# Kernel optimization log

Measured on AMD Instinct MI355X. Metric: run time of the kernel, lower is better.

## Reference

```python
"""One inference step (DEPTH layers) of a hybrid decoder with parallel gated branches.

Each layer: h = RMSNorm(x); ONE combined input projection of h whose columns are
partitioned into
  branch A (chunked gMLP spatial gating, 8 head groups of 128 channels):
      u_a, v_a (gMLP halves, GELU), gate_a (SiLU gate path)
  branch B (short gated convolution, 8 channel groups of 128 channels):
      c_b (pre-conv gate C), b_b (post-conv gate B), h_b (W_in x), gate_b (SiLU gate path)
  merge gates m_a, m_b (per-channel sigmoid gates, D_MODEL wide, one per branch).
Branch A: s = W_s(group) @ LN(v_a) + b within 128-position chunks (causal lower-
triangular W_s), y_a = u_a * s * silu(gate_a).
Branch B: y_b = b_b * conv3_causal(c_b * h_b) * silu(gate_b).
Merge: m = sig(m_a) * (y_a @ W_a2d) + sig(m_b) * (y_b @ W_b2d); x += m @ W_o.
Per-layer embedding: x += sigmoid(RMSNorm(x) @ W_pg) * (p[i] @ W_pp).
Final RMSNorm.

Inputs:
  x_prompt   (BATCH, SEQ, D_MODEL)            positions 0..SEQ-1
  x_sample   (DEC_BATCH, DEC_SEQ, D_MODEL)     positions PAST_LEN..PAST_LEN+DEC_SEQ-1
  state_conv (DEPTH, DEC_BATCH, CONV_W-1, W_B) last 2 conv-input rows of each running sequence
  p_prompt   (DEPTH, BATCH, SEQ, P_DIM), p_sample (DEPTH, DEC_BATCH, DEC_SEQ, P_DIM)
  weights (leading DEPTH axis) and final_norm_g (D_MODEL,)
Outputs (tuple):
  y_prompt          (BATCH, SEQ, D_MODEL)
  y_sample          (DEC_BATCH, DEC_SEQ, D_MODEL)
  conv_state_prompt (DEPTH, BATCH, CONV_W-1, W_B)      last 2 conv-input rows of the prompts
  conv_state_sample (DEPTH, DEC_BATCH, CONV_W-1, W_B)  updated conv buffers of the samples
  v_rows_prompt     (DEPTH, BATCH, R_P, W_A)   normalised v rows of the prompt's current (last) chunk,
                                               R_P = SEQ - CHUNK*floor((SEQ-1)/CHUNK)
  v_rows_sample     (DEPTH, DEC_BATCH, DEC_SEQ, W_A) normalised v rows of the new chunk started at PAST_LEN
"""
import jax, jax.numpy as jnp
from jax import lax
import numpy as np

D_MODEL = 1024
BATCH = 8
SEQ = 2048
DEPTH = 1
DEC_BATCH = 128
DEC_SEQ = 4

CHUNK = 128
H_A = 8
W_A = D_MODEL
DH_A = W_A // H_A
W_B = D_MODEL
CONV_W = 3
P_DIM = 256
EPS = 1e-6
LN_EPS = 1e-5
SPLIT_WIDTHS = [W_A, W_A, W_A, W_B, W_B, W_B, W_B, D_MODEL, D_MODEL]
SPLIT_IDX = [int(i) for i in np.cumsum(SPLIT_WIDTHS)[:-1]]
IN_COLS = int(sum(SPLIT_WIDTHS))


def rms_norm(x, g):
    xf = x.astype(jnp.float32)
    y = xf * lax.rsqrt(jnp.mean(xf * xf, axis=-1, keepdims=True) + EPS)
    return (y * g.astype(jnp.float32)).astype(x.dtype)


def layer_norm(x, g, b):
    xf = x.astype(jnp.float32)
    mu = jnp.mean(xf, axis=-1, keepdims=True)
    var = jnp.mean(jnp.square(xf - mu), axis=-1, keepdims=True)
    y = (xf - mu) * lax.rsqrt(var + LN_EPS)
    return (y * g.astype(jnp.float32) + b.astype(jnp.float32)).astype(x.dtype)


def chunk_spatial_mix(v, w_s, b_s):
    """v: (B, L, W_A); w_s: (H_A, CHUNK, CHUNK); b_s: (H_A, CHUNK).
    Chunks start at position 0 of v (chunk-aligned); causal within each chunk."""
    bsz, L, _ = v.shape
    n = -(-L // CHUNK)
    pad = n * CHUNK - L
    vp = jnp.pad(v, ((0, 0), (0, pad), (0, 0))).reshape(bsz, n, CHUNK, H_A, DH_A)
    mask = jnp.tril(jnp.ones((CHUNK, CHUNK), dtype=bool))
    w = jnp.where(mask[None], w_s, jnp.zeros_like(w_s))
    s = jnp.einsum('hts,bnshd->bnthd', w, vp) + jnp.transpose(b_s)[None, None, :, :, None]
    return s.reshape(bsz, n * CHUNK, W_A)[:, :L]


def causal_conv(u, state, conv_w):
    """u: (B, L, W_B); state: (B, CONV_W-1, W_B) previous inputs; conv_w: (CONV_W, W_B)."""
    L = u.shape[1]
    full = jnp.concatenate([state.astype(u.dtype), u], axis=1)
    y = conv_w[0] * full[:, 0:L]
    for k in range(1, CONV_W):
        y = y + conv_w[k] * full[:, k:k + L]
    return y, full[:, -(CONV_W - 1):]


def mixer_layer(x, p, conv_state, norm_g, w_in, ln_v_g, ln_v_b, w_s, b_s, conv_w,
                w_a_out, w_b_out, w_o, pe_norm_g, w_pe_gate, w_pe_proj):
    h = rms_norm(x, norm_g)
    z = jnp.einsum('bld,de->ble', h, w_in)
    u_a, v_a, gate_a, c_b, b_b, h_b, gate_b, m_a, m_b = jnp.split(z, SPLIT_IDX, axis=-1)
    u_a = jax.nn.gelu(u_a)
    v_a = layer_norm(jax.nn.gelu(v_a), ln_v_g, ln_v_b)
    s = chunk_spatial_mix(v_a, w_s, b_s)
    y_a = u_a * s * jax.nn.silu(gate_a)
    conv_out, new_conv = causal_conv(c_b * h_b, conv_state, conv_w)
    y_b = b_b * conv_out * jax.nn.silu(gate_b)
    merged = (jax.nn.sigmoid(m_a) * jnp.einsum('blw,wd->bld', y_a, w_a_out)
              + jax.nn.sigmoid(m_b) * jnp.einsum('blw,wd->bld', y_b, w_b_out))
    x = x + jnp.einsum('bld,de->ble', merged, w_o)
    pe_gate = jax.nn.sigmoid(jnp.einsum('bld,de->ble', rms_norm(x, pe_norm_g), w_pe_gate))
    x = x + pe_gate * jnp.einsum('blp,pd->bld', p, w_pe_proj)
    L = v_a.shape[1]
    start = ((L - 1) // CHUNK) * CHUNK
    return x, new_conv, v_a[:, start:]


def setup_inputs(seed: int = 0) -> dict:
    key = jax.random.key(seed)
    ks = jax.random.split(key, 20)
    f32 = jnp.float32
    nrm = lambda k, shape, scale: jax.random.normal(k, shape, f32) * scale
    return {
        "x_prompt": nrm(ks[0], (BATCH, SEQ, D_MODEL), 1.0),
        "x_sample": nrm(ks[1], (DEC_BATCH, DEC_SEQ, D_MODEL), 1.0),
        "state_conv": nrm(ks[2], (DEPTH, DEC_BATCH, CONV_W - 1, W_B), 0.5),
        "p_prompt": nrm(ks[3], (DEPTH, BATCH, SEQ, P_DIM), 1.0),
        "p_sample": nrm(ks[4], (DEPTH, DEC_BATCH, DEC_SEQ, P_DIM), 1.0),
        "norm_g": 1.0 + nrm(ks[5], (DEPTH, D_MODEL), 0.1),
        "w_in": nrm(ks[6], (DEPTH, D_MODEL, IN_COLS), D_MODEL ** -0.5),
        "ln_v_g": 1.0 + nrm(ks[7], (DEPTH, W_A), 0.1),
        "ln_v_b": nrm(ks[8], (DEPTH, W_A), 0.02),
        "w_s": nrm(ks[9], (DEPTH, H_A, CHUNK, CHUNK), 0.5 * CHUNK ** -0.5),
        "b_s": 1.0 + nrm(ks[10], (DEPTH, H_A, CHUNK), 0.1),
        "conv_w": nrm(ks[11], (DEPTH, CONV_W, W_B), CONV_W ** -0.5),
        "w_a_out": nrm(ks[12], (DEPTH, W_A, D_MODEL), W_A ** -0.5),
        "w_b_out": nrm(ks[13], (DEPTH, W_B, D_MODEL), W_B ** -0.5),
        "w_o": nrm(ks[14], (DEPTH, D_MODEL, D_MODEL), D_MODEL ** -0.5),
        "pe_norm_g": 1.0 + nrm(ks[15], (DEPTH, D_MODEL), 0.1),
        "w_pe_gate": nrm(ks[16], (DEPTH, D_MODEL, D_MODEL), D_MODEL ** -0.5),
        "w_pe_proj": nrm(ks[17], (DEPTH, P_DIM, D_MODEL), P_DIM ** -0.5),
        "final_norm_g": 1.0 + nrm(ks[18], (D_MODEL,), 0.1),
    }


def reference(x_prompt, x_sample, state_conv, p_prompt, p_sample, norm_g, w_in, ln_v_g,
              ln_v_b, w_s, b_s, conv_w, w_a_out, w_b_out, w_o, pe_norm_g, w_pe_gate,
              w_pe_proj, final_norm_g):
    xp, xs = x_prompt, x_sample
    conv_p_list, conv_s_list, v_p_list, v_s_list = [], [], [], []
    zero_state = jnp.zeros((x_prompt.shape[0], CONV_W - 1, W_B), x_prompt.dtype)
    for i in range(DEPTH):
        params = (norm_g[i], w_in[i], ln_v_g[i], ln_v_b[i], w_s[i], b_s[i], conv_w[i],
                  w_a_out[i], w_b_out[i], w_o[i], pe_norm_g[i], w_pe_gate[i], w_pe_proj[i])
        xp, cp, vp = mixer_layer(xp, p_prompt[i], zero_state, *params)
        xs, cs, vs = mixer_layer(xs, p_sample[i], state_conv[i], *params)
        conv_p_list.append(cp)
        conv_s_list.append(cs)
        v_p_list.append(vp)
        v_s_list.append(vs)
    y_prompt = rms_norm(xp, final_norm_g)
    y_sample = rms_norm(xs, final_norm_g)
    conv_state_prompt = jnp.stack(conv_p_list)
    conv_state_sample = jnp.stack(conv_s_list)
    v_rows_prompt = jnp.stack(v_p_list)
    v_rows_sample = jnp.stack(v_s_list)
    return (y_prompt, y_sample, conv_state_prompt, conv_state_sample, v_rows_prompt, v_rows_sample)
```

## Files before the change

kernel.hip:

```cpp
#include <hip/hip_runtime.h>
#include <hip/hip_cooperative_groups.h>
#include <cstdio>
#include <cstdint>
namespace cg = cooperative_groups;

#ifndef MK_N_LAUNCHES
#define MK_N_LAUNCHES 1
#endif

#ifndef MK_REPEAT
#define MK_REPEAT -1
#endif
#define LAS __attribute__((address_space(3)))
typedef unsigned short bf16_t;
typedef short bf16x8 __attribute__((ext_vector_type(8)));
typedef float f32x4 __attribute__((ext_vector_type(4)));
typedef float f32x2 __attribute__((ext_vector_type(2)));
typedef unsigned u32x4 __attribute__((ext_vector_type(4)));
typedef unsigned u32x2 __attribute__((ext_vector_type(2)));
typedef short v4i16_t __attribute__((ext_vector_type(4)));

constexpr int D = 1024, NPROMPT = 8 * 2048, NSAMPLE = 128 * 4, M = NPROMPT + NSAMPLE;
constexpr int NIN = 9 * 1024, PD = 256, NPM = M / 256;
constexpr float EPS = 1e-6f, LN_EPS = 1e-5f;
constexpr size_t O_YP = 0, O_YS = (size_t)NPROMPT * D, O_CP = (size_t)M * D, O_CS = O_CP + 8 * 2 * 1024, O_VP = O_CS + 128 * 2 * 1024, O_VS = O_VP + 8 * 128 * 1024;
constexpr size_t U = (size_t)M * D * 2;
constexpr size_t WS_W1 = 0;
constexpr size_t WS_W2 = WS_W1 + (size_t)NIN * D * 2;
constexpr size_t WS_W3 = WS_W2 + (size_t)2048 * D * 2;
constexpr size_t WS_W4 = WS_W3 + (size_t)D * D * 2;
constexpr size_t WS_W5 = WS_W4 + (size_t)D * D * 2;
constexpr size_t WS_WS = WS_W5 + (size_t)D * PD * 2;
constexpr size_t WS_PB = WS_WS + (size_t)8 * 128 * 128 * 2;
constexpr size_t WS_VST = WS_PB + (size_t)M * PD * 2;
constexpr size_t WS_ST1 = WS_VST + (size_t)M * 16 * 8;
constexpr size_t WS_ST2 = WS_ST1 + (size_t)M * 16 * 4;
constexpr size_t WS_INV = WS_ST2 + (size_t)M * 16 * 4;
constexpr size_t WS_S0 = WS_INV + 131072;
constexpr size_t WS_SMB = WS_S0 + 6 * U;
constexpr size_t WS_CTL = WS_SMB + 6 * 1048576;
constexpr size_t CTL_BYTES = 65536;
constexpr int CW_CNT = 4096;
constexpr size_t WS_END = WS_CTL + CTL_BYTES;
static_assert(WS_END <= 268435456ull, "workspace map exceeds 256 MiB");
static_assert(WS_S0 % 256 == 0 && WS_PB % 256 == 0 && WS_VST % 256 == 0, "alignment");

__device__ __forceinline__ unsigned cvt_pk_bf16(float lo, float hi) { unsigned r; asm volatile("v_cvt_pk_bf16_f32 %0, %1, %2" : "=v"(r) : "v"(lo), "v"(hi)); return r; }
__device__ __forceinline__ unsigned f2bf(float f) { unsigned u = __builtin_bit_cast(unsigned, f); return (u + 0x7fffu + ((u >> 16) & 1u)) >> 16; }
__device__ __forceinline__ float bflo(unsigned w) { return __builtin_bit_cast(float, w << 16); }
__device__ __forceinline__ float bfhi(unsigned w) { return __builtin_bit_cast(float, w & 0xffff0000u); }
__device__ __forceinline__ float fsigmoid(float x) { return __builtin_amdgcn_rcpf(1.0f + __builtin_amdgcn_exp2f(-1.4426950409f * x)); }
__device__ __forceinline__ float fsilu(float x) { return x * fsigmoid(x); }
__device__ __forceinline__ float fgelu(float x) { const float u = x * (1.5957691216f + 0.0713548163f * x * x); return x * fsigmoid(u); }
__device__ __forceinline__ float wave_sum(float v) {
#pragma unroll
    for (int o = 1; o < 64; o <<= 1) v += __shfl_xor(v, o);
    return v;
}
__device__ __forceinline__ unsigned q8(float v) { return (unsigned)(v * 255.0f + 0.5f); }
__device__ __forceinline__ unsigned pack4_u8(float a, float b, float c, float d) { return q8(a) | (q8(b) << 8) | (q8(c) << 16) | (q8(d) << 24); }
#define UNPACK8_U8(V_, F_) do { F_[0] = (float)((V_)[0] & 255u); F_[1] = (float)(((V_)[0] >> 8) & 255u); F_[2] = (float)(((V_)[0] >> 16) & 255u); F_[3] = (float)((V_)[0] >> 24); \
                                F_[4] = (float)((V_)[1] & 255u); F_[5] = (float)(((V_)[1] >> 8) & 255u); F_[6] = (float)(((V_)[1] >> 16) & 255u); F_[7] = (float)((V_)[1] >> 24); } while (0)
#define UNPACK8(V_, F_) do { F_[0] = bflo((V_)[0]); F_[1] = bfhi((V_)[0]); F_[2] = bflo((V_)[1]); F_[3] = bfhi((V_)[1]); F_[4] = bflo((V_)[2]); F_[5] = bfhi((V_)[2]); F_[6] = bflo((V_)[3]); F_[7] = bfhi((V_)[3]); } while (0)

namespace pg8 {
constexpr int BM = 256, BK = 64, HALF = 128, HTB = HALF * BK * 2, STAGE_BYTES = 8 * HTB, NXCD = 8, WGM = 8;
__host__ __device__ __forceinline__ int lds_byte(int r, int c) { const int st = (r >> 4) * 2 + (c >> 5), rr = r & 15, cc = c & 31, ob = rr * 64 + cc * 2; return st * 1024 + (ob ^ (((ob >> 9) & 1) << 5)); }
__host__ __device__ __forceinline__ void stage_rc(int b, int& R, int& C) { const int st = b / 1024, sb = b % 1024, swz = sb ^ (((sb >> 9) & 1) << 5); R = (st >> 1) * 16 + swz / 64; C = (st & 1) * 32 + (swz % 64) / 2; }
__host__ __device__ __forceinline__ int perm32(int rho) { const int n = rho >> 4, i = rho & 15; return 8 * (i >> 2) + 4 * n + (i & 3); }

struct Unit { int pm, pn, rm, rn, half; };
struct Gemm { const bf16_t* A; const bf16_t* Bt; int M, N, K; };

struct StaticOrder {
    int nM, nN, nwg, G, c;
    __host__ __device__ void init(int M_, int N_, int G_, int c_) { nM = M_ / BM; nN = N_ / BM; nwg = nM * nN; G = G_; c = c_; }
    __host__ __device__ bool next(int i, Unit& u) const {
        const long L = (long)i * G + c; if (L >= nwg) return false;
        int wgid = (int)L; { const int q = nwg / NXCD, r = nwg % NXCD, xcd = wgid % NXCD, off = wgid / NXCD; wgid = (xcd < r ? xcd * (q + 1) : r * (q + 1) + (xcd - r) * q) + off; }
        const int nig = WGM * nN, gid = wgid / nig, fm = gid * WGM, gsz = (nM - fm) < WGM ? (nM - fm) : WGM;
        u.pm = fm + ((wgid % nig) % gsz); u.pn = (wgid % nig) / gsz; u.rm = u.pm; u.rn = u.pn; u.half = 0; return true;
    }
    __device__ __forceinline__ void a_ready(const Unit&) const {}
    __device__ __forceinline__ void done(const Unit&) const {}
};
struct PairOrder {
    StaticOrder so; int dM, dN;
    __host__ __device__ void init(int M_, int N_, int G_, int c_, int Mstack) { so.init(M_, N_, G_, c_); dM = Mstack / BM; dN = N_ / BM; }
    __host__ __device__ bool next(int i, Unit& u) const {
        Unit t; if (!so.next(i >> 1, t)) return false;
        const int h = i & 1; u.rm = t.pm; u.rn = t.pn; u.half = h; u.pm = t.pm + h * dM; u.pn = t.pn + h * dN; return true;
    }
    __device__ __forceinline__ void a_ready(const Unit&) const {}
    __device__ __forceinline__ void done(const Unit&) const {}
};
// ... 317 lines not shown
#pragma unroll
                    for (int i = 0; i < 4; ++i) { o[i] = acc[ai][bj][m][0][i]; o[4 + i] = acc[ai][bj][m][1][i]; }
                    *(u32x4*)(O + (size_t)(row0 + ai * 128 + m * 16) * 1024 + col0 + bj * 128) = PACK8(o);
                }
        return false;
    }
};

struct Epi3 {
    static constexpr bool PERM = true;
    const bf16_t* XBn; const float* inv; bf16_t* X1b; float* st1;
    __device__ __forceinline__ void init(f32x4 (&acc)[2][2][4][2], const Unit& u, int wr, int wc, int fr, int fq) const {
        const int row0 = u.rm * 256 + wr * 64 + fr, col0 = u.rn * 256 + wc * 32 + 8 * fq;
        u32x4 xw[2][4][2]; float iv[2][4];
#pragma unroll
        for (int ai = 0; ai < 2; ++ai)
#pragma unroll
            for (int m = 0; m < 4; ++m) {
                iv[ai][m] = inv[row0 + ai * 128 + m * 16];
#pragma unroll
                for (int bj = 0; bj < 2; ++bj) xw[ai][m][bj] = __builtin_nontemporal_load((const u32x4*)(XBn + (size_t)(row0 + ai * 128 + m * 16) * 1024 + col0 + bj * 128));
            }
#pragma unroll
        for (int ai = 0; ai < 2; ++ai)
#pragma unroll
            for (int m = 0; m < 4; ++m)
#pragma unroll
                for (int bj = 0; bj < 2; ++bj) {
                    float xv[8]; UNPACK8(xw[ai][m][bj], xv);
                    acc[ai][bj][m][0] = (f32x4){xv[0], xv[1], xv[2], xv[3]} * iv[ai][m]; acc[ai][bj][m][1] = (f32x4){xv[4], xv[5], xv[6], xv[7]} * iv[ai][m];
                }
    }
    __device__ __forceinline__ bool operator()(f32x4 (&acc)[2][2][4][2], const Unit& u, int wr, int wc, int fr, int fq) const {
        const int row0 = u.rm * 256 + wr * 64 + fr, col0 = u.rn * 256 + wc * 32 + 8 * fq;
#pragma unroll
        for (int ai = 0; ai < 2; ++ai)
#pragma unroll
            for (int m = 0; m < 4; ++m) {
                const int row = row0 + ai * 128 + m * 16;
                float ss = 0.f;
#pragma unroll
                for (int bj = 0; bj < 2; ++bj) {
                    const f32x4 v0 = acc[ai][bj][m][0], v1 = acc[ai][bj][m][1];
                    *(u32x4*)(X1b + (size_t)row * 1024 + col0 + bj * 128) = (u32x4){cvt_pk_bf16(v0[0], v0[1]), cvt_pk_bf16(v0[2], v0[3]), cvt_pk_bf16(v1[0], v1[1]), cvt_pk_bf16(v1[2], v1[3])};
                    ss += (v0[0] * v0[0] + v0[1] * v0[1]) + (v0[2] * v0[2] + v0[3] * v0[3]) + (v1[0] * v1[0] + v1[1] * v1[1]) + (v1[2] * v1[2] + v1[3] * v1[3]);
                }
                ss += __shfl_xor(ss, 16); ss += __shfl_xor(ss, 32);
                if (fq == 0) st1[(size_t)row * 16 + u.rn * 4 + wc] = ss;
            }
        return false;
    }
};

__device__ __forceinline__ void wait_count(unsigned* p, unsigned want) {
    for (unsigned sp = 0; sp < (1u << 20); ++sp) {
        if ((unsigned)__builtin_amdgcn_readfirstlane(__hip_atomic_load(p, __ATOMIC_RELAXED, __HIP_MEMORY_SCOPE_AGENT)) >= want) break;
        __builtin_amdgcn_s_sleep(4);
    }
    __builtin_amdgcn_fence(__ATOMIC_ACQUIRE, "agent");
}
struct Epi4 {
    static constexpr bool PERM = true;
    EPI_ZERO_INIT
    const bf16_t* X1b; const bf16_t* PB; const float* st1; float* out; float* st2; unsigned* cnt; const float* fg; LAS unsigned char* lds;
    __device__ __forceinline__ bool operator()(f32x4 (&acc)[2][2][4][2], const Unit& u, int wr, int wc, int fr, int fq) const {
        const int row0 = u.rm * 256 + wr * 64 + fr, col0 = u.rn * 256 + wc * 32 + 8 * fq;
        const int tidq = (wr * 4 + wc) * 64 + fq * 16 + fr;
        LAS float* Pw = (LAS float*)(lds + 132096);
        LAS float* Sr = Pw + 1024;
#pragma unroll
        for (int ai = 0; ai < 2; ++ai)
#pragma unroll
            for (int mp = 0; mp < 2; ++mp) {
                u32x4 xw[2][2], pw[2][2]; f32x4 p4[2];
#pragma unroll
                for (int mm = 0; mm < 2; ++mm) {
                    const int row = row0 + ai * 128 + (2 * mp + mm) * 16;
                    p4[mm] = *(const f32x4*)(st1 + (size_t)row * 16 + 4 * fq);
#pragma unroll
                    for (int bj = 0; bj < 2; ++bj) { const size_t off = (size_t)row * 1024 + col0 + bj * 128; xw[mm][bj] = *(const u32x4*)(X1b + off); pw[mm][bj] = __builtin_nontemporal_load((const u32x4*)(PB + off)); }
                }
#pragma unroll
                for (int mm = 0; mm < 2; ++mm) {
                    const int m = 2 * mp + mm;
                    float s1 = (p4[mm][0] + p4[mm][1]) + (p4[mm][2] + p4[mm][3]); s1 += __shfl_xor(s1, 16); s1 += __shfl_xor(s1, 32);
                    const float rstd = __builtin_amdgcn_rsqf(s1 * (1.0f / 1024.0f) + EPS);
                    float ss = 0.f;
#pragma unroll
                    for (int bj = 0; bj < 2; ++bj) {
                        float xv[8], pv[8]; UNPACK8(xw[mm][bj], xv); UNPACK8(pw[mm][bj], pv);
                        f32x4 v0, v1;
#pragma unroll
                        for (int i = 0; i < 4; ++i) { v0[i] = xv[i] + fsigmoid(rstd * acc[ai][bj][m][0][i]) * pv[i]; v1[i] = xv[4 + i] + fsigmoid(rstd * acc[ai][bj][m][1][i]) * pv[4 + i]; }
                        acc[ai][bj][m][0] = v0; acc[ai][bj][m][1] = v1;
                        ss += (v0[0] * v0[0] + v0[1] * v0[1]) + (v0[2] * v0[2] + v0[3] * v0[3]) + (v1[0] * v1[0] + v1[1] * v1[1]) + (v1[2] * v1[2] + v1[3] * v1[3]);
                    }
                    ss += __shfl_xor(ss, 16); ss += __shfl_xor(ss, 32);
                    if (fq == 0) Pw[(ai * 128 + wr * 64 + m * 16 + fr) * 4 + wc] = ss;
                }
                asm volatile("" ::: "memory");
            }
        asm volatile("s_waitcnt lgkmcnt(0)" ::: "memory"); __builtin_amdgcn_s_barrier(); asm volatile("" ::: "memory");
        float* slot = st2 + (size_t)(u.rm * 256 + (tidq & 255)) * 16;
        if (tidq < 256) { const f32x4 p = *(const LAS f32x4*)(Pw + tidq * 4);
            __hip_atomic_store(slot + u.rn, (p[0] + p[1]) + (p[2] + p[3]), __ATOMIC_RELAXED, __HIP_MEMORY_SCOPE_AGENT); }
        asm volatile("s_waitcnt vmcnt(0)" ::: "memory"); __builtin_amdgcn_s_barrier(); asm volatile("" ::: "memory");
        unsigned* pc = cnt + 64 * u.rm;
        if (tidq == 0) __hip_atomic_fetch_add(pc, 1u, __ATOMIC_RELAXED, __HIP_MEMORY_SCOPE_AGENT);
        f32x4 gv[2][2];
#pragma unroll
        for (int bj = 0; bj < 2; ++bj) { gv[bj][0] = *(const f32x4*)(fg + col0 + bj * 128); gv[bj][1] = *(const f32x4*)(fg + col0 + bj * 128 + 4); }
        if (tidq < 64) wait_count(pc, 4u);
        asm volatile("s_waitcnt vmcnt(0) lgkmcnt(0)" ::: "memory"); __builtin_amdgcn_s_barrier(); asm volatile("" ::: "memory");
        if (tidq < 256) {
            const unsigned long long q0 = __hip_atomic_load((unsigned long long*)slot, __ATOMIC_RELAXED, __HIP_MEMORY_SCOPE_AGENT), q1 = __hip_atomic_load((unsigned long long*)slot + 1, __ATOMIC_RELAXED, __HIP_MEMORY_SCOPE_AGENT);
            const float s2 = (__uint_as_float((unsigned)q0) + __uint_as_float((unsigned)(q0 >> 32))) + (__uint_as_float((unsigned)q1) + __uint_as_float((unsigned)(q1 >> 32)));
            Sr[tidq] = __builtin_amdgcn_rsqf(s2 * (1.0f / 1024.0f) + EPS);
        }
        asm volatile("s_waitcnt lgkmcnt(0)" ::: "memory"); __builtin_amdgcn_s_barrier(); asm volatile("" ::: "memory");
#pragma unroll
        for (int ai = 0; ai < 2; ++ai)
#pragma unroll
            for (int m = 0; m < 4; ++m) {
                const int rl = ai * 128 + wr * 64 + m * 16 + fr; const float rstd2 = Sr[rl];
#pragma unroll
                for (int bj = 0; bj < 2; ++bj) {
                    const size_t off = (size_t)(u.rm * 256 + rl) * 1024 + col0 + bj * 128;
                    __builtin_nontemporal_store(acc[ai][bj][m][0] * rstd2 * gv[bj][0], (f32x4*)(out + off)); __builtin_nontemporal_store(acc[ai][bj][m][1] * rstd2 * gv[bj][1], (f32x4*)(out + off + 4));
                }
            }
        return false;
    }
};

template <int K>
__device__ __forceinline__ f32x4 thin_gemm(LAS unsigned char* lds, const bf16_t* A, const bf16_t* Bt, int wave, int lane, int tid) {
    const int fr = lane & 15, g4 = lane >> 4, kw = wave * (K / 8);
    f32x4 acc[2][4];
#pragma unroll
    for (int i = 0; i < 2; ++i)
#pragma unroll
        for (int j = 0; j < 4; ++j) acc[i][j] = (f32x4){0.f, 0.f, 0.f, 0.f};
#pragma unroll
    for (int ks = 0; ks < K / 256; ++ks) {
        const int k = kw + 32 * ks + 8 * g4;
        bf16x8 af[2], bf[4];
#pragma unroll
        for (int i = 0; i < 2; ++i) af[i] = *(const bf16x8*)(A + (size_t)(16 * i + fr) * K + k);
#pragma unroll
        for (int j = 0; j < 4; ++j) bf[j] = *(const bf16x8*)(Bt + (size_t)(16 * j + fr) * K + k);
#pragma unroll
        for (int i = 0; i < 2; ++i)
#pragma unroll
            for (int j = 0; j < 4; ++j) acc[i][j] = __builtin_amdgcn_mfma_f32_16x16x32_bf16(bf[j], af[i], acc[i][j], 0, 0, 0);
    }
    LAS float* red = (LAS float*)lds;
#pragma unroll
    for (int i = 0; i < 2; ++i)
#pragma unroll
        for (int j = 0; j < 4; ++j) *(LAS f32x4*)(red + wave * 2176 + (16 * i + fr) * 68 + 16 * j + 4 * g4) = acc[i][j];
    __syncthreads();
    f32x4 sum = (f32x4){0.f, 0.f, 0.f, 0.f};
#pragma unroll
    for (int w = 0; w < 8; ++w) sum += *(const LAS f32x4*)(red + w * 2176 + (tid >> 4) * 68 + 4 * (tid & 15));
    __syncthreads();
    return sum;
}

__device__ __forceinline__ f32x4 thin_gemm_s(LAS unsigned char* lds, const bf16_t* A, const bf16_t* Bt, int wave, int lane, int tid) {
    constexpr int K = 1024, KH = 512, PITCH = 1040;
    const int fr = lane & 15, g4 = lane >> 4;
    f32x4 acc[2][4];
#pragma unroll
    for (int i = 0; i < 2; ++i)
#pragma unroll
        for (int j = 0; j < 4; ++j) acc[i][j] = (f32x4){0.f, 0.f, 0.f, 0.f};
    u32x4 st[12];
#pragma unroll
    for (int i = 0; i < 12; ++i) { const int r = wave * 12 + i; const bf16_t* rp = r < 32 ? A + (size_t)r * K : Bt + (size_t)(r - 32) * K; st[i] = *(const u32x4*)(rp + lane * 8); }
#pragma unroll
    for (int h = 0; h < 2; ++h) {
#pragma unroll
// ... 86 lines not shown
        } else {
            XB_SPIN(xb_ld(&bar[XB_XGEN(b.x)]) == gen, bar);
            __builtin_amdgcn_fence(__ATOMIC_ACQUIRE, "agent");
            asm volatile("s_waitcnt vmcnt(0)" ::: "memory");
        }
    }
    __syncthreads();
}

constexpr int NWAVES = 8, NTHREADS = 512;
constexpr int LDS_BYTES = 147456;
struct Args { const float* in[19]; float* out; unsigned char* ws; int ph_lo, ph_hi; };

__device__ __forceinline__ void p0_transpose_item(const float* W, int K, int Nsrc, int srccol  , bf16_t* WT, int r0d, const float* ksc, LAS float* scr, int kb, int lane) {
    const int k0 = 64 * kb, nq = lane & 7, kr = lane >> 3;
    f32x4 v[8]; float sc[8];
#pragma unroll
    for (int j = 0; j < 8; ++j) { v[j] = __builtin_nontemporal_load((const f32x4*)(W + (size_t)(k0 + 8 * j + kr) * Nsrc + srccol)); sc[j] = ksc ? ksc[k0 + 8 * j + kr] : 1.0f; }
#pragma unroll
    for (int j = 0; j < 8; ++j) { LAS float* d = scr + (8 * j + kr) * 33 + 4 * nq; d[0] = v[j][0] * sc[j]; d[1] = v[j][1] * sc[j]; d[2] = v[j][2] * sc[j]; d[3] = v[j][3] * sc[j]; }
    asm volatile("s_waitcnt lgkmcnt(0)" ::: "memory");
    const int c = lane & 7;
#pragma unroll
    for (int j = 0; j < 4; ++j) { const int n = (lane >> 3) + 8 * j; const LAS float* s = scr + (8 * c) * 33 + n;
        u32x4 o; o.x = cvt_pk_bf16(s[0 * 33], s[1 * 33]); o.y = cvt_pk_bf16(s[2 * 33], s[3 * 33]); o.z = cvt_pk_bf16(s[4 * 33], s[5 * 33]); o.w = cvt_pk_bf16(s[6 * 33], s[7 * 33]);
        *(u32x4*)(WT + (size_t)(r0d + n) * K + k0 + 8 * c) = o; }
    asm volatile("s_waitcnt lgkmcnt(0)" ::: "memory");
}
__device__ __forceinline__ int w1_src_col(int r) {
    const int pn = r >> 8, j = r & 255;
    if (pn < 8)  return ((j >> 7) ? 2 : 0) * 1024 + 128 * pn + (j & 127);
    if (pn < 24) { const int bj = j >> 7, n = (j >> 2) & 1, wc = (j >> 5) & 3, fq = (j >> 3) & 3; const int sec = bj ? (n ? 6 : 4) : (n ? 5 : 3); return sec * 1024 + 64 * (pn - 8) + 16 * wc + 4 * fq; }
    if (pn < 28) return 1 * 1024 + 256 * (pn - 24) + j;
    if (pn < 32) return 7 * 1024 + 256 * (pn - 28) + j;
    return 8 * 1024 + 256 * (pn - 32) + j;
}

__global__ void __launch_bounds__(NTHREADS, 2) mk_fwd(Args args) {
    extern __shared__ __attribute__((aligned(16))) unsigned char lds_raw[];
    LAS unsigned char* lds = (LAS unsigned char*)lds_raw;
    cg::grid_group grid = cg::this_grid();
    const int tid = threadIdx.x, lane = tid & 63, wave = __builtin_amdgcn_readfirstlane(tid >> 6);
    const int G = gridDim.x, bx = blockIdx.x;
    const int gw = bx * NWAVES + wave, NGW = G * NWAVES;
    unsigned char* ws = args.ws; float* out = args.out;
    const float *x_p = args.in[0], *x_s = args.in[1], *state_conv = args.in[2], *p_p = args.in[3], *p_s = args.in[4], *norm_g = args.in[5], *w_in = args.in[6],
                *ln_g = args.in[7], *ln_b = args.in[8], *w_s = args.in[9], *b_s = args.in[10], *conv_w = args.in[11], *w_a = args.in[12], *w_b = args.in[13], *w_o = args.in[14],
                *pe_g = args.in[15], *w_pg = args.in[16], *w_pp = args.in[17], *fin_g = args.in[18];
    bf16_t *W1 = (bf16_t*)(ws + WS_W1), *W2 = (bf16_t*)(ws + WS_W2), *W3 = (bf16_t*)(ws + WS_W3), *W4 = (bf16_t*)(ws + WS_W4), *W5 = (bf16_t*)(ws + WS_W5), *WS = (bf16_t*)(ws + WS_WS);
    bf16_t* PBIN = (bf16_t*)(ws + WS_PB);
    float* INV = (float*)(ws + WS_INV);
    f32x2* VST = (f32x2*)(ws + WS_VST); float* ST1 = (float*)(ws + WS_ST1); float* ST2 = (float*)(ws + WS_ST2);
    bf16_t *S0 = (bf16_t*)(ws + WS_S0), *S1 = (bf16_t*)(ws + WS_S0 + U), *S2 = (bf16_t*)(ws + WS_S0 + 2 * U), *S3 = (bf16_t*)(ws + WS_S0 + 3 * U), *S4 = (bf16_t*)(ws + WS_S0 + 4 * U), *S5 = (bf16_t*)(ws + WS_S0 + 5 * U);
    bf16_t *XB = S1, *YA = S0, *UG = S2, *YB = S3, *PBUF = S4, *VG = S5, *MG = S2, *X1B = S0; bf16_t* SMB = (bf16_t*)(ws + WS_SMB);
    unsigned char *SAq = (unsigned char*)out, *SBq = (unsigned char*)out + (size_t)M * D;
    const int lo = args.ph_lo, hi = args.ph_hi;
#define IN(k) (lo <= (k) && (k) < hi)
    if (tid < 16) ((LAS unsigned*)(lds + 131072 + 64))[tid] = 0u;
    __syncthreads();
    const XcdBarrier bar = xcd_barrier_post((unsigned*)(ws + WS_CTL), (volatile LAS unsigned*)(lds + 131072 + 64));
    if (hi > 1000) grid.sync();
#define GRID_BAR() xcd_barrier(bar)
#define SEAM(k) do { if (IN(k) && IN((k) + 1)) { GRID_BAR(); if (MK_REPEAT == 11) GRID_BAR(); } } while (0)

    if (IN(0)) for (int rep = 0; rep < (MK_REPEAT == 0 ? 2 : 1); ++rep) { if (rep) GRID_BAR();
        LAS float* scr = (LAS float*)(lds + wave * 16384);
        constexpr int I1 = 16 * 288, I5 = 4 * 32;
        constexpr int NITEMS = I1 + I5;
        for (int it = gw; it < NITEMS; it += NGW) {
            int r = it;
            if (r < I1) { const int kb = r / 288, nb = r % 288; p0_transpose_item(w_in, 1024, NIN, w1_src_col(nb * 32 + 4 * (lane & 7)), W1, nb * 32, norm_g, scr, kb, lane); continue; } r -= I1;
            p0_transpose_item(w_pp, 256, 1024, (r % 32) * 32 + 4 * (lane & 7), W5, (r % 32) * 32, nullptr, scr, r / 32, lane);
        }
        for (int t = 0; ; ++t) {
            int m0;
            if (G == 256) { if (t < 4) m0 = 2048 * (bx & 7) + 64 * (bx >> 3) + 8 * wave + 2 * t; else if (t == 4 && wave == 0) m0 = NPROMPT + 2 * bx; else break; }
            else { m0 = 2 * gw + 2 * NGW * t; if (m0 >= M) break; }
            f32x4 v[2][4], pv[2]; float ssum[2];
#pragma unroll
            for (int r = 0; r < 2; ++r) {
                const int m = m0 + r;
                const float* xr = m < NPROMPT ? x_p + (size_t)m * D : x_s + (size_t)(m - NPROMPT) * D;
                const float* pr = m < NPROMPT ? p_p + (size_t)m * PD : p_s + (size_t)(m - NPROMPT) * PD;
#pragma unroll
                for (int j = 0; j < 4; ++j) v[r][j] = __builtin_nontemporal_load((const f32x4*)(xr + 4 * lane + 256 * j));
                pv[r] = __builtin_nontemporal_load((const f32x4*)(pr + 4 * lane));
            }
#pragma unroll
            for (int r = 0; r < 2; ++r) { float q = 0.f;
#pragma unroll
                for (int j = 0; j < 4; ++j) q += (v[r][j][0] * v[r][j][0] + v[r][j][1] * v[r][j][1]) + (v[r][j][2] * v[r][j][2] + v[r][j][3] * v[r][j][3]);
                ssum[r] = q; }
#pragma unroll
            for (int o = 1; o < 64; o <<= 1) { ssum[0] += __shfl_xor(ssum[0], o); ssum[1] += __shfl_xor(ssum[1], o); }
#pragma unroll
            for (int r = 0; r < 2; ++r) {
                const int m = m0 + r; const float rstd = __builtin_amdgcn_rsqf(ssum[r] * (1.0f / D) + EPS);
                if (lane == 0) INV[m] = __builtin_amdgcn_rcpf(rstd);
#pragma unroll
                for (int j = 0; j < 4; ++j) *(u32x2*)(XB + (size_t)m * D + 4 * lane + 256 * j) = (u32x2){cvt_pk_bf16(v[r][j][0] * rstd, v[r][j][1] * rstd), cvt_pk_bf16(v[r][j][2] * rstd, v[r][j][3] * rstd)};
                *(u32x2*)(PBIN + (size_t)m * PD + 4 * lane) = (u32x2){cvt_pk_bf16(pv[r][0], pv[r][1]), cvt_pk_bf16(pv[r][2], pv[r][3])};
            }
        }
    }
    SEAM(0);
    if (MK_REPEAT == 8) { GRID_BAR(); GRID_BAR(); GRID_BAR(); GRID_BAR(); }

    if (IN(1)) {
// ... 159 lines not shown
#pragma unroll
                    for (int t = 0; t < 4; ++t) {
                        const size_t off = (size_t)(R0 + t) * 1024 + ch;
                        float s0 = b_s[h * 128 + t], s1 = s0;
#pragma unroll
                        for (int s = 0; s <= t; ++s) { const float wv = w_s[(size_t)h * 16384 + t * 128 + s]; s0 += wv * vn[s][0]; s1 += wv * vn[s][1]; }
                        const size_t so = (size_t)(4 * b + t) * 1024 + ch;
                        const unsigned uw = *(const unsigned*)(UG + off), cw = *(const unsigned*)(SMB + SM_CHS + so), bw = *(const unsigned*)(SMB + SM_BGS + so);
                        *(unsigned*)(YA + off) = cvt_pk_bf16(bflo(uw) * s0, bfhi(uw) * s1);
                        const f32x2 cu = (f32x2){bflo(cw), bfhi(cw)};
                        *(unsigned*)(YB + off) = cvt_pk_bf16(bflo(bw) * (c0[0] * q2[0] + c1[0] * q1[0] + c2[0] * cu[0]), bfhi(bw) * (c0[1] * q2[1] + c1[1] * q1[1] + c2[1] * cu[1]));
                        q2 = q1; q1 = cu;
                    }
                }
                __syncthreads();
            }
        }
    }
    SEAM(2);

    if (IN(3)) {
        for (int rep = 0; rep < (MK_REPEAT == 3 ? 2 : 1); ++rep)
        { pg8::Gemm g{YA, W2, NPROMPT, D, D}; pg8::PairOrder S; S.init(NPROMPT, D, G, bx, 3 * M);
          Epi2 E{SAq, SBq, MG};
          pg8::gemm_phase<Epi2, pg8::PairOrder, true, true>(lds, g, S, E); }
        for (int c = bx; c < 256; c += G) {
            const int r0 = NPROMPT + 32 * (c >> 4), c0 = 64 * (c & 15);
            const f32x4 pa = thin_gemm_s(lds, YA + (size_t)r0 * D, W2 + (size_t)c0 * D, wave, lane, tid);
            const f32x4 pb = thin_gemm_s(lds, YB + (size_t)r0 * D, W2 + (size_t)(1024 + c0) * D, wave, lane, tid);
            const size_t off = (size_t)(r0 + (tid >> 4)) * D + c0 + 4 * (tid & 15);
            const unsigned wa = *(const unsigned*)(SAq + off), wb = *(const unsigned*)(SBq + off); const float k = 1.0f / 255.0f;
            *(u32x2*)(MG + off) = (u32x2){cvt_pk_bf16(((float)(wa & 255u) * pa[0] + (float)(wb & 255u) * pb[0]) * k, ((float)((wa >> 8) & 255u) * pa[1] + (float)((wb >> 8) & 255u) * pb[1]) * k),
                                          cvt_pk_bf16(((float)((wa >> 16) & 255u) * pa[2] + (float)((wb >> 16) & 255u) * pb[2]) * k, ((float)(wa >> 24) * pa[3] + (float)(wb >> 24) * pb[3]) * k)};
        }
    }
    SEAM(3);

    if (IN(4)) for (int rep = 0; rep < (MK_REPEAT == 4 ? 2 : 1); ++rep) { if (rep) GRID_BAR();
        { pg8::Gemm g{MG, W3, NPROMPT, D, D}; pg8::StaticOrder S; S.init(NPROMPT, D, G, bx);
          Epi3 E{XB, INV, X1B, ST1};
          pg8::gemm_phase<Epi3, pg8::StaticOrder, true, true>(lds, g, S, E); }
        for (int c = bx; c < 256; c += G) {
            const int r0 = NPROMPT + 32 * (c >> 4), c0 = 64 * (c & 15), row = r0 + (tid >> 4), col = c0 + 4 * (tid & 15);
            const f32x4 xv = *(const f32x4*)(x_s + (size_t)(row - NPROMPT) * D + col);
            const f32x4 v = xv + thin_gemm_s(lds, MG + (size_t)r0 * D, W3 + (size_t)c0 * D, wave, lane, tid);
            *(u32x2*)(X1B + (size_t)row * D + col) = (u32x2){cvt_pk_bf16(v[0], v[1]), cvt_pk_bf16(v[2], v[3])};
            float ss = (v[0] * v[0] + v[1] * v[1]) + (v[2] * v[2] + v[3] * v[3]);
            ss += __shfl_xor(ss, 1); ss += __shfl_xor(ss, 2); ss += __shfl_xor(ss, 4); ss += __shfl_xor(ss, 8);
            if ((tid & 15) == 0) ST1[(size_t)row * 16 + (c & 15)] = ss;
        }
    }
    SEAM(4);

    if (IN(5)) {
        unsigned* CNT = (unsigned*)(ws + WS_CTL) + CW_CNT;
        { pg8::Gemm g{X1B, W4, NPROMPT, D, D}; pg8::StaticOrder S; S.init(NPROMPT, D, G, bx);
          Epi4 E{X1B, PBUF, ST1, out, ST2, CNT, fin_g, lds};
          if (G == 256) pg8::gemm_phase<Epi4, pg8::StaticOrder, true, true>(lds, g, S, E); }
        for (int c = bx; c < 256; c += G) {
            const int r0 = NPROMPT + 32 * (c >> 4), c0 = 64 * (c & 15), row = r0 + (tid >> 4), col = c0 + 4 * (tid & 15);
            const u32x2 xw = *(const u32x2*)(X1B + (size_t)row * D + col);
            float s1 = ST1[(size_t)row * 16 + (tid & 15)];
            s1 += __shfl_xor(s1, 1); s1 += __shfl_xor(s1, 2); s1 += __shfl_xor(s1, 4); s1 += __shfl_xor(s1, 8);
            const float rstd = __builtin_amdgcn_rsqf(s1 * (1.0f / 1024.0f) + EPS);
            const f32x4 gq = thin_gemm_s(lds, X1B + (size_t)r0 * D, W4 + (size_t)c0 * D, wave, lane, tid);
            const f32x4 pq = thin_gemm<256>(lds, PBIN + (size_t)r0 * PD, W5 + (size_t)c0 * PD, wave, lane, tid);
            f32x4 v;
            v[0] = bflo(xw[0]) + fsigmoid(rstd * gq[0]) * pq[0]; v[1] = bfhi(xw[0]) + fsigmoid(rstd * gq[1]) * pq[1];
            v[2] = bflo(xw[1]) + fsigmoid(rstd * gq[2]) * pq[2]; v[3] = bfhi(xw[1]) + fsigmoid(rstd * gq[3]) * pq[3];
            float ss = (v[0] * v[0] + v[1] * v[1]) + (v[2] * v[2] + v[3] * v[3]);
            ss += __shfl_xor(ss, 1); ss += __shfl_xor(ss, 2); ss += __shfl_xor(ss, 4); ss += __shfl_xor(ss, 8);
            if ((tid & 15) == 0) __hip_atomic_store(ST2 + (size_t)row * 16 + (c & 15), ss, __ATOMIC_RELAXED, __HIP_MEMORY_SCOPE_AGENT);
            asm volatile("s_waitcnt vmcnt(0)" ::: "memory");
            __syncthreads();
            unsigned* pc = CNT + 64 * (64 + (c >> 4));
            if (tid == 0) __hip_atomic_fetch_add(pc, 1u, __ATOMIC_RELAXED, __HIP_MEMORY_SCOPE_AGENT);
            if (wave == 0) wait_count(pc, 16u);
            __syncthreads();
            float s2 = __hip_atomic_load(ST2 + (size_t)row * 16 + (tid & 15), __ATOMIC_RELAXED, __HIP_MEMORY_SCOPE_AGENT);
            s2 += __shfl_xor(s2, 1); s2 += __shfl_xor(s2, 2); s2 += __shfl_xor(s2, 4); s2 += __shfl_xor(s2, 8);
            const float rstd2 = __builtin_amdgcn_rsqf(s2 * (1.0f / 1024.0f) + EPS);
            *(f32x4*)(out + (size_t)row * D + col) = v * rstd2 * *(const f32x4*)(fin_g + col);
        }
    }
    if (MK_REPEAT == 107 && IN(7)) {
        pg8::Gemm g{XB, W1, M, NIN, D}; pg8::StaticOrder S; S.init(M, NIN, G, bx);
        EpiRaw E{S0};
        pg8::gemm_phase<EpiRaw, pg8::StaticOrder, true, true>(lds, g, S, E);
    }
#undef IN
#undef SEAM
}

extern "C" void kernel_launch(void* const* d_in, const int* in_sizes, int n_in, void* d_out, int out_size, void* d_ws, size_t ws_size, hipStream_t stream) {
    static int grid = 0;
    if (grid == 0) {
        if (n_in != 19 || ws_size < WS_END) { fprintf(stderr, "kernel_launch: unexpected problem (n_in %d, ws %zu < %zu)\n", n_in, ws_size, (size_t)WS_END); grid = -1; return; }
        int dev = 0, cus = 0, per_cu = 0;
        (void)hipGetDevice(&dev);
        (void)hipDeviceGetAttribute(&cus, hipDeviceAttributeMultiprocessorCount, dev);
        if (hipFuncSetAttribute((const void*)mk_fwd, hipFuncAttributeMaxDynamicSharedMemorySize, LDS_BYTES) != hipSuccess) { fprintf(stderr, "kernel_launch: hipFuncSetAttribute failed\n"); grid = -1; return; }
        if (hipOccupancyMaxActiveBlocksPerMultiprocessor(&per_cu, (const void*)mk_fwd, NTHREADS, LDS_BYTES) != hipSuccess || per_cu < 1) { fprintf(stderr, "kernel_launch: occupancy query says %d\n", per_cu); per_cu = 1; }
        (void)hipGetLastError();
        grid = cus * per_cu;
        if (grid <= 0) grid = 256;
    }
    if (grid < 0) return;
    (void)hipMemsetAsync((unsigned char*)d_ws + WS_CTL, 0, CTL_BYTES, stream);
    if (MK_REPEAT == 12) { (void)hipMemsetAsync((unsigned char*)d_ws + WS_CTL, 0, CTL_BYTES, stream); (void)hipMemsetAsync((unsigned char*)d_ws + WS_CTL, 0, CTL_BYTES, stream); }
    Args a{};
    for (int i = 0; i < 19; ++i) a.in[i] = (const float*)d_in[i];
    a.out = (float*)d_out; a.ws = (unsigned char*)d_ws;
#if MK_N_LAUNCHES == 1
    a.ph_lo = 0; a.ph_hi = 7;
    { void* kargs[] = {&a};
      if (MK_REPEAT == 9) { (void)hipLaunchCooperativeKernel((const void*)mk_fwd, dim3(grid), dim3(NTHREADS), kargs, LDS_BYTES, stream);
                            (void)hipMemsetAsync((unsigned char*)d_ws + WS_CTL, 0, CTL_BYTES, stream); }
      if (MK_REPEAT == 10) { Args e0 = a; e0.ph_lo = 0; e0.ph_hi = 0; void* k0[] = {&e0};
                            (void)hipLaunchCooperativeKernel((const void*)mk_fwd, dim3(grid), dim3(NTHREADS), k0, LDS_BYTES, stream);
                            (void)hipMemsetAsync((unsigned char*)d_ws + WS_CTL, 0, CTL_BYTES, stream); }
      hipError_t e = hipLaunchCooperativeKernel((const void*)mk_fwd, dim3(grid), dim3(NTHREADS), kargs, LDS_BYTES, stream);
      if (e != hipSuccess) fprintf(stderr, "cooperative launch failed: %s (grid %d)\n", hipGetErrorString(e), grid);
      if (MK_REPEAT >= 100) {
          Args e1 = a; e1.ph_lo = MK_REPEAT - 100; e1.ph_hi = MK_REPEAT - 99; void* k1[] = {&e1};
          (void)hipMemsetAsync((unsigned char*)d_ws + WS_CTL, 0, CTL_BYTES, stream);
          (void)hipLaunchCooperativeKernel((const void*)mk_fwd, dim3(grid), dim3(NTHREADS), k1, LDS_BYTES, stream);
          if (MK_REPEAT == 101) { Args e2 = a; e2.ph_lo = 6; e2.ph_hi = 7; void* k2[] = {&e2};
              (void)hipMemsetAsync((unsigned char*)d_ws + WS_CTL, 0, CTL_BYTES, stream);
              (void)hipLaunchCooperativeKernel((const void*)mk_fwd, dim3(grid), dim3(NTHREADS), k2, LDS_BYTES, stream); }
      } }
#else
    for (int ph = 0; ph < 7; ++ph) {
        a.ph_lo = ph; a.ph_hi = ph + 1;
        hipLaunchKernelGGL(mk_fwd, dim3(grid), dim3(NTHREADS), LDS_BYTES, stream, a);
    }
// ... 3 lines not shown
```

Baseline: 579.7 us.

## Replace in-epilogue row-counter spin waits with separate final RMSNorm phase

The phase-5 GEMM epilogue and the sample-row path no longer spin on per-row-block atomic counters to collect cross-tile sum-of-squares before applying the final RMSNorm. Instead they write the pre-norm residual as bf16 into a scratch buffer plus partial sums, and a new grid-synchronised phase 6 reads these back, normalises and writes fp32 output. This removes the inter-block waiting and the dependence on G==256 co-residency, at the cost of an extra grid barrier, an extra bf16 round trip through memory, and an extra rounding of the residual to bf16 before normalisation. PBUF and SMB buffers are also relocated (PBUF into the output region), and the workspace map is shrunk.

```diff
diff --git a/kernel.hip b/kernel.hip
--- a/kernel.hip
+++ b/kernel.hip
@@ -37,10 +37,8 @@
 constexpr size_t WS_ST2 = WS_ST1 + (size_t)M * 16 * 4;
 constexpr size_t WS_INV = WS_ST2 + (size_t)M * 16 * 4;
 constexpr size_t WS_S0 = WS_INV + 131072;
-constexpr size_t WS_SMB = WS_S0 + 6 * U;
-constexpr size_t WS_CTL = WS_SMB + 6 * 1048576;
-constexpr size_t CTL_BYTES = 65536;
-constexpr int CW_CNT = 4096;
+constexpr size_t WS_CTL = WS_S0 + 6 * U;
+constexpr size_t CTL_BYTES = 16384;
 constexpr size_t WS_END = WS_CTL + CTL_BYTES;
 static_assert(WS_END <= 268435456ull, "workspace map exceeds 256 MiB");
 static_assert(WS_S0 % 256 == 0 && WS_PB % 256 == 0 && WS_VST % 256 == 0, "alignment");
@@ -464,22 +462,12 @@
     }
 };
 
-__device__ __forceinline__ void wait_count(unsigned* p, unsigned want) {
-    for (unsigned sp = 0; sp < (1u << 20); ++sp) {
-        if ((unsigned)__builtin_amdgcn_readfirstlane(__hip_atomic_load(p, __ATOMIC_RELAXED, __HIP_MEMORY_SCOPE_AGENT)) >= want) break;
-        __builtin_amdgcn_s_sleep(4);
-    }
-    __builtin_amdgcn_fence(__ATOMIC_ACQUIRE, "agent");
-}
 struct Epi4 {
     static constexpr bool PERM = true;
     EPI_ZERO_INIT
-    const bf16_t* X1b; const bf16_t* PB; const float* st1; float* out; float* st2; unsigned* cnt; const float* fg; LAS unsigned char* lds;
+    const bf16_t* X1b; const bf16_t* PB; const float* st1; bf16_t* X2b; float* st2;
     __device__ __forceinline__ bool operator()(f32x4 (&acc)[2][2][4][2], const Unit& u, int wr, int wc, int fr, int fq) const {
         const int row0 = u.rm * 256 + wr * 64 + fr, col0 = u.rn * 256 + wc * 32 + 8 * fq;
-        const int tidq = (wr * 4 + wc) * 64 + fq * 16 + fr;
-        LAS float* Pw = (LAS float*)(lds + 132096);
-        LAS float* Sr = Pw + 1024;
 #pragma unroll
         for (int ai = 0; ai < 2; ++ai)
 #pragma unroll
@@ -494,52 +482,24 @@
                 }
 #pragma unroll
                 for (int mm = 0; mm < 2; ++mm) {
-                    const int m = 2 * mp + mm;
+                    const int m = 2 * mp + mm, row = row0 + ai * 128 + m * 16;
                     float s1 = (p4[mm][0] + p4[mm][1]) + (p4[mm][2] + p4[mm][3]); s1 += __shfl_xor(s1, 16); s1 += __shfl_xor(s1, 32);
                     const float rstd = __builtin_amdgcn_rsqf(s1 * (1.0f / 1024.0f) + EPS);
                     float ss = 0.f;
 #pragma unroll
                     for (int bj = 0; bj < 2; ++bj) {
+                        const size_t off = (size_t)row * 1024 + col0 + bj * 128;
                         float xv[8], pv[8]; UNPACK8(xw[mm][bj], xv); UNPACK8(pw[mm][bj], pv);
                         f32x4 v0, v1;
 #pragma unroll
                         for (int i = 0; i < 4; ++i) { v0[i] = xv[i] + fsigmoid(rstd * acc[ai][bj][m][0][i]) * pv[i]; v1[i] = xv[4 + i] + fsigmoid(rstd * acc[ai][bj][m][1][i]) * pv[4 + i]; }
-                        acc[ai][bj][m][0] = v0; acc[ai][bj][m][1] = v1;
+                        *(u32x4*)(X2b + off) = (u32x4){cvt_pk_bf16(v0[0], v0[1]), cvt_pk_bf16(v0[2], v0[3]), cvt_pk_bf16(v1[0], v1[1]), cvt_pk_bf16(v1[2], v1[3])};
                         ss += (v0[0] * v0[0] + v0[1] * v0[1]) + (v0[2] * v0[2] + v0[3] * v0[3]) + (v1[0] * v1[0] + v1[1] * v1[1]) + (v1[2] * v1[2] + v1[3] * v1[3]);
                     }
                     ss += __shfl_xor(ss, 16); ss += __shfl_xor(ss, 32);
-                    if (fq == 0) Pw[(ai * 128 + wr * 64 + m * 16 + fr) * 4 + wc] = ss;
+                    if (fq == 0) st2[(size_t)row * 16 + u.rn * 4 + wc] = ss;
                 }
                 asm volatile("" ::: "memory");
-            }
-        asm volatile("s_waitcnt lgkmcnt(0)" ::: "memory"); __builtin_amdgcn_s_barrier(); asm volatile("" ::: "memory");
-        float* slot = st2 + (size_t)(u.rm * 256 + (tidq & 255)) * 16;
-        if (tidq < 256) { const f32x4 p = *(const LAS f32x4*)(Pw + tidq * 4);
-            __hip_atomic_store(slot + u.rn, (p[0] + p[1]) + (p[2] + p[3]), __ATOMIC_RELAXED, __HIP_MEMORY_SCOPE_AGENT); }
-        asm volatile("s_waitcnt vmcnt(0)" ::: "memory"); __builtin_amdgcn_s_barrier(); asm volatile("" ::: "memory");
-        unsigned* pc = cnt + 64 * u.rm;
-        if (tidq == 0) __hip_atomic_fetch_add(pc, 1u, __ATOMIC_RELAXED, __HIP_MEMORY_SCOPE_AGENT);
-        f32x4 gv[2][2];
-#pragma unroll
-        for (int bj = 0; bj < 2; ++bj) { gv[bj][0] = *(const f32x4*)(fg + col0 + bj * 128); gv[bj][1] = *(const f32x4*)(fg + col0 + bj * 128 + 4); }
-        if (tidq < 64) wait_count(pc, 4u);
-        asm volatile("s_waitcnt vmcnt(0) lgkmcnt(0)" ::: "memory"); __builtin_amdgcn_s_barrier(); asm volatile("" ::: "memory");
-        if (tidq < 256) {
-            const unsigned long long q0 = __hip_atomic_load((unsigned long long*)slot, __ATOMIC_RELAXED, __HIP_MEMORY_SCOPE_AGENT), q1 = __hip_atomic_load((unsigned long long*)slot + 1, __ATOMIC_RELAXED, __HIP_MEMORY_SCOPE_AGENT);
-            const float s2 = (__uint_as_float((unsigned)q0) + __uint_as_float((unsigned)(q0 >> 32))) + (__uint_as_float((unsigned)q1) + __uint_as_float((unsigned)(q1 >> 32)));
-            Sr[tidq] = __builtin_amdgcn_rsqf(s2 * (1.0f / 1024.0f) + EPS);
-        }
-        asm volatile("s_waitcnt lgkmcnt(0)" ::: "memory"); __builtin_amdgcn_s_barrier(); asm volatile("" ::: "memory");
-#pragma unroll
-        for (int ai = 0; ai < 2; ++ai)
-#pragma unroll
-            for (int m = 0; m < 4; ++m) {
-                const int rl = ai * 128 + wr * 64 + m * 16 + fr; const float rstd2 = Sr[rl];
-#pragma unroll
-                for (int bj = 0; bj < 2; ++bj) {
-                    const size_t off = (size_t)(u.rm * 256 + rl) * 1024 + col0 + bj * 128;
-                    __builtin_nontemporal_store(acc[ai][bj][m][0] * rstd2 * gv[bj][0], (f32x4*)(out + off)); __builtin_nontemporal_store(acc[ai][bj][m][1] * rstd2 * gv[bj][1], (f32x4*)(out + off + 4));
-                }
             }
         return false;
     }
@@ -732,8 +692,9 @@
     float* INV = (float*)(ws + WS_INV);
     f32x2* VST = (f32x2*)(ws + WS_VST); float* ST1 = (float*)(ws + WS_ST1); float* ST2 = (float*)(ws + WS_ST2);
     bf16_t *S0 = (bf16_t*)(ws + WS_S0), *S1 = (bf16_t*)(ws + WS_S0 + U), *S2 = (bf16_t*)(ws + WS_S0 + 2 * U), *S3 = (bf16_t*)(ws + WS_S0 + 3 * U), *S4 = (bf16_t*)(ws + WS_S0 + 4 * U), *S5 = (bf16_t*)(ws + WS_S0 + 5 * U);
-    bf16_t *XB = S1, *YA = S0, *UG = S2, *YB = S3, *PBUF = S4, *VG = S5, *MG = S2, *X1B = S0; bf16_t* SMB = (bf16_t*)(ws + WS_SMB);
+    bf16_t *XB = S1, *YA = S0, *UG = S2, *YB = S3, *SMB = S4, *VG = S5, *MG = S2, *X1B = S0, *X2B = S4;
     unsigned char *SAq = (unsigned char*)out, *SBq = (unsigned char*)out + (size_t)M * D;
+    bf16_t* PBUF = (bf16_t*)((unsigned char*)out + 2 * (size_t)M * D);
     const int lo = args.ph_lo, hi = args.ph_hi;
 #define IN(k) (lo <= (k) && (k) < hi)
     if (tid < 16) ((LAS unsigned*)(lds + 131072 + 64))[tid] = 0u;
@@ -999,11 +960,10 @@
     }
     SEAM(4);
 
-    if (IN(5)) {
-        unsigned* CNT = (unsigned*)(ws + WS_CTL) + CW_CNT;
+    if (IN(5)) for (int rep = 0; rep < (MK_REPEAT == 5 ? 2 : 1); ++rep) { if (rep) GRID_BAR();
         { pg8::Gemm g{X1B, W4, NPROMPT, D, D}; pg8::StaticOrder S; S.init(NPROMPT, D, G, bx);
-          Epi4 E{X1B, PBUF, ST1, out, ST2, CNT, fin_g, lds};
-          if (G == 256) pg8::gemm_phase<Epi4, pg8::StaticOrder, true, true>(lds, g, S, E); }
+          Epi4 E{X1B, PBUF, ST1, X2B, ST2};
+          pg8::gemm_phase<Epi4, pg8::StaticOrder, true, true>(lds, g, S, E); }
         for (int c = bx; c < 256; c += G) {
             const int r0 = NPROMPT + 32 * (c >> 4), c0 = 64 * (c & 15), row = r0 + (tid >> 4), col = c0 + 4 * (tid & 15);
             const u32x2 xw = *(const u32x2*)(X1B + (size_t)row * D + col);
@@ -1015,19 +975,60 @@
             f32x4 v;
             v[0] = bflo(xw[0]) + fsigmoid(rstd * gq[0]) * pq[0]; v[1] = bfhi(xw[0]) + fsigmoid(rstd * gq[1]) * pq[1];
             v[2] = bflo(xw[1]) + fsigmoid(rstd * gq[2]) * pq[2]; v[3] = bfhi(xw[1]) + fsigmoid(rstd * gq[3]) * pq[3];
+            *(u32x2*)(X2B + (size_t)row * D + col) = (u32x2){cvt_pk_bf16(v[0], v[1]), cvt_pk_bf16(v[2], v[3])};
             float ss = (v[0] * v[0] + v[1] * v[1]) + (v[2] * v[2] + v[3] * v[3]);
             ss += __shfl_xor(ss, 1); ss += __shfl_xor(ss, 2); ss += __shfl_xor(ss, 4); ss += __shfl_xor(ss, 8);
-            if ((tid & 15) == 0) __hip_atomic_store(ST2 + (size_t)row * 16 + (c & 15), ss, __ATOMIC_RELAXED, __HIP_MEMORY_SCOPE_AGENT);
-            asm volatile("s_waitcnt vmcnt(0)" ::: "memory");
-            __syncthreads();
-            unsigned* pc = CNT + 64 * (64 + (c >> 4));
-            if (tid == 0) __hip_atomic_fetch_add(pc, 1u, __ATOMIC_RELAXED, __HIP_MEMORY_SCOPE_AGENT);
-            if (wave == 0) wait_count(pc, 16u);
-            __syncthreads();
-            float s2 = __hip_atomic_load(ST2 + (size_t)row * 16 + (tid & 15), __ATOMIC_RELAXED, __HIP_MEMORY_SCOPE_AGENT);
-            s2 += __shfl_xor(s2, 1); s2 += __shfl_xor(s2, 2); s2 += __shfl_xor(s2, 4); s2 += __shfl_xor(s2, 8);
-            const float rstd2 = __builtin_amdgcn_rsqf(s2 * (1.0f / 1024.0f) + EPS);
-            *(f32x4*)(out + (size_t)row * D + col) = v * rstd2 * *(const f32x4*)(fin_g + col);
+            if ((tid & 15) == 0) ST2[(size_t)row * 16 + (c & 15)] = ss;
+        }
+    }
+    SEAM(5);
+
+    if (IN(6)) {
+        f32x4 gv[4];
+#pragma unroll
+        for (int j = 0; j < 4; ++j) gv[j] = *(const f32x4*)(fin_g + 4 * lane + 256 * j);
+        if (G == 256) {
+            const int mb = 2048 * (bx & 7) + 64 * (bx >> 3) + 8 * wave;
+            u32x2 xw[8][4]; float p[8];
+#pragma unroll
+            for (int r = 0; r < 8; ++r) {
+#pragma unroll
+                for (int j = 0; j < 4; ++j) xw[r][j] = __builtin_nontemporal_load((const u32x2*)(X2B + (size_t)(mb + r) * D + 4 * lane + 256 * j));
+                p[r] = lane < 16 ? ST2[(size_t)(mb + r) * 16 + lane] : 0.f;
+            }
+#pragma unroll
+            for (int o = 1; o < 16; o <<= 1) {
+#pragma unroll
+                for (int r = 0; r < 8; ++r) p[r] += __shfl_xor(p[r], o);
+            }
+#pragma unroll
+            for (int r = 0; r < 8; ++r) {
+                const float rstd = __builtin_amdgcn_rsqf(__shfl(p[r], 0) * (1.0f / D) + EPS);
+                float* xr = out + (size_t)(mb + r) * D;
+#pragma unroll
+                for (int j = 0; j < 4; ++j) __builtin_nontemporal_store((f32x4){bflo(xw[r][j][0]), bfhi(xw[r][j][0]), bflo(xw[r][j][1]), bfhi(xw[r][j][1])} * rstd * gv[j], (f32x4*)(xr + 4 * lane + 256 * j));
+            }
+        }
+        for (int t = (G == 256 ? 4 : 0); ; ++t) {
+            int m0;
+            if (G == 256) { if (t == 4 && wave == 0) m0 = NPROMPT + 2 * bx; else break; }
+            else { m0 = 2 * gw + 2 * NGW * t; if (m0 >= M) break; }
+            u32x2 xw[2][4]; float p[2];
+#pragma unroll
+            for (int r = 0; r < 2; ++r) {
+#pragma unroll
+                for (int j = 0; j < 4; ++j) xw[r][j] = __builtin_nontemporal_load((const u32x2*)(X2B + (size_t)(m0 + r) * D + 4 * lane + 256 * j));
+                p[r] = lane < 16 ? ST2[(size_t)(m0 + r) * 16 + lane] : 0.f;
+            }
+#pragma unroll
+            for (int o = 1; o < 16; o <<= 1) { p[0] += __shfl_xor(p[0], o); p[1] += __shfl_xor(p[1], o); }
+#pragma unroll
+            for (int r = 0; r < 2; ++r) {
+                const float rstd = __builtin_amdgcn_rsqf(__shfl(p[r], 0) * (1.0f / D) + EPS);
+                float* xr = out + (size_t)(m0 + r) * D;
+#pragma unroll
+                for (int j = 0; j < 4; ++j) __builtin_nontemporal_store((f32x4){bflo(xw[r][j][0]), bfhi(xw[r][j][0]), bflo(xw[r][j][1]), bfhi(xw[r][j][1])} * rstd * gv[j], (f32x4*)(xr + 4 * lane + 256 * j));
+            }
         }
     }
     if (MK_REPEAT == 107 && IN(7)) {
```

Measured after the change: 575.8 us. Within noise of the previous version (-0.7%).
